# Kernel optimization log

Hardware: AMD Instinct MI355X
Metric: run time of the kernel (lower is better)

## Reference

```python
"""Hybrid streaming encoder trunk: one inference step for two request groups sharing weights.

Each layer (DEPTH layers, identical structure, separate weights):
  adaLN(c) -> shift/scale/gate for two sub-layers
  mixing sub-layer: RMSNorm, modulate, ONE combined input projection D_MODEL -> D_IN whose columns are
    partitioned into  [pool channels (512) | sgu u (512) | sgu v (512)],
    mixer A: multi-scale causal average pooling (4 channel groups, trailing windows 2/4/8/16,
             cumulative-sum form) minus the token, per-group linear map, per-channel scale
    mixer B: gMLP spatial gating unit on 128-position chunks, 4 head groups, each with its own
             lower-triangular (diagonal included) 128x128 position-mixing matrix and bias
    outputs concatenated [A | B] -> ONE output projection -> gated residual add
  channel sub-layer: RMSNorm, modulate, squared-ReLU MLP (4*D_MODEL) -> gated residual add
Final RMSNorm.

Inputs:
  x_prompt   (BATCH, SEQ, D_MODEL)          first frames of new streams, positions 0..SEQ-1
  x_sample   (DEC_BATCH, DEC_SEQ, D_MODEL)  next frames, positions PAST_LEN..PAST_LEN+DEC_SEQ-1
  state_pool (DEPTH, DEC_BATCH, POOL_KEEP, POOL_WIDTH)  last 15 pooling-input rows per layer
  c_prompt   (BATCH, D_MODEL), c_sample (DEC_BATCH, D_MODEL)  conditioning vectors
  weights (leading DEPTH axis where per layer)
Output tuple:
  y_prompt             (BATCH, SEQ, D_MODEL)
  y_sample             (DEC_BATCH, DEC_SEQ, D_MODEL)
  state_pool_prompt    (DEPTH, BATCH, POOL_KEEP, POOL_WIDTH)      pooling rows left by the prompt
  state_pool_sample    (DEPTH, DEC_BATCH, POOL_KEEP, POOL_WIDTH)  updated pooling rows of the sample group
  state_sgu_v_sample   (DEPTH, DEC_BATCH, DEC_SEQ, SGU_WIDTH)     normalised v rows of the open 128-chunk
"""
import jax, jax.numpy as jnp
from jax import lax

D_MODEL = 1024
BATCH = 16
SEQ = 4096
DEPTH = 2
DEC_BATCH = 8
DEC_SEQ = 64
PAST_LEN = 4096

D_MIX = D_MODEL
POOL_WIDTH = D_MIX // 2
POOL_GROUPS = 4
POOL_GROUP_DIM = POOL_WIDTH // POOL_GROUPS
POOL_WINDOWS = (2, 4, 8, 16)
POOL_KEEP = max(POOL_WINDOWS) - 1
SGU_WIDTH = D_MIX - POOL_WIDTH
SGU_HEADS = 4
SGU_HEAD_DIM = SGU_WIDTH // SGU_HEADS
SGU_CHUNK = 128
D_IN = POOL_WIDTH + 2 * SGU_WIDTH
D_FF = 4 * D_MODEL
N_MOD = 6
EPS = 1e-6


def rms_norm(x, g):
    xf = x.astype(jnp.float32)
    y = xf * lax.rsqrt(jnp.mean(xf * xf, axis=-1, keepdims=True) + EPS)
    return (y * g.astype(jnp.float32)).astype(x.dtype)


def layer_norm(x, g, b):
    xf = x.astype(jnp.float32)
    mu = jnp.mean(xf, axis=-1, keepdims=True)
    var = jnp.mean(jnp.square(xf - mu), axis=-1, keepdims=True)
    y = (xf - mu) * lax.rsqrt(var + EPS)
    return (y * g.astype(jnp.float32) + b.astype(jnp.float32)).astype(x.dtype)


def pool_mixer(a, prev, pos0, w_pool, scale):
    """a: (B, L, POOL_WIDTH), prev: (B, POOL_KEEP, POOL_WIDTH) earlier pooling-input rows.
    Trailing mean over window w (count = frames available) minus the token, per-group linear, scale."""
    B, L, _ = a.shape
    xp = jnp.concatenate([prev.astype(a.dtype), a], axis=1)
    xf = xp.astype(jnp.float32)
    csum = jnp.concatenate([jnp.zeros((B, 1, POOL_WIDTH), jnp.float32),
                            jnp.cumsum(xf, axis=1)], axis=1)
    pos = pos0 + jnp.arange(L, dtype=jnp.int32)
    means = []
    for g, w in enumerate(POOL_WINDOWS):
        sl = slice(g * POOL_GROUP_DIM, (g + 1) * POOL_GROUP_DIM)
        hi = csum[:, POOL_KEEP + 1:, sl]
        lo = csum[:, POOL_KEEP + 1 - w:POOL_KEEP + 1 - w + L, sl]
        cnt = jnp.minimum(pos + 1, w).astype(jnp.float32)
        means.append((hi - lo) / cnt[None, :, None])
    pooled = jnp.concatenate(means, axis=-1)
    d = (pooled - a.astype(jnp.float32)).astype(a.dtype)
    d = d.reshape(B, L, POOL_GROUPS, POOL_GROUP_DIM)
    out = jnp.einsum('blgc,gcd->blgd', d, w_pool).reshape(B, L, POOL_WIDTH) * scale
    new_prev = xp[:, -POOL_KEEP:]
    return out, new_prev


def spatial_gating(u, v, w_s, b_s):
    """u, v: (B, L, SGU_WIDTH); chunks of SGU_CHUNK positions (or one open chunk of L < SGU_CHUNK).
    out = u * (tril(W_s) v + b) per head group."""
    B, L, _ = v.shape
    T = min(L, SGU_CHUNK)
    n = L // T
    mask = jnp.tril(jnp.ones((T, T), dtype=bool))
    w = jnp.where(mask[None], w_s[:, :T, :T], jnp.zeros((), w_s.dtype))
    vh = v.reshape(B, n, T, SGU_HEADS, SGU_HEAD_DIM)
    mixed = jnp.einsum('hts,bnshc->bnthc', w, vh) + b_s[:, :T].T[None, None, :, :, None]
    return u * mixed.reshape(B, L, SGU_WIDTH)


def trunk_layer(x, c, prev_pool, pos0, w_ada, b_ada, norm_mix_g, w_in, w_pool, pool_scale,
                v_norm_g, v_norm_b, w_spatial, b_spatial, w_out, norm_ffn_g, w_ff1, w_ff2):
    mod = jax.nn.silu(c) @ w_ada + b_ada
    sh1, sc1, g1, sh2, sc2, g2 = jnp.split(mod, N_MOD, axis=-1)
    h = rms_norm(x, norm_mix_g) * (1.0 + sc1[:, None]) + sh1[:, None]
    z = h @ w_in
    a = z[..., :POOL_WIDTH]
    u = jax.nn.gelu(z[..., POOL_WIDTH:POOL_WIDTH + SGU_WIDTH], approximate=False)
    v = layer_norm(jax.nn.gelu(z[..., POOL_WIDTH + SGU_WIDTH:], approximate=False), v_norm_g, v_norm_b)
    ya, new_prev = pool_mixer(a, prev_pool, pos0, w_pool, pool_scale)
    yb = spatial_gating(u, v, w_spatial, b_spatial)
    x = x + g1[:, None] * (jnp.concatenate([ya, yb], axis=-1) @ w_out)
    h2 = rms_norm(x, norm_ffn_g) * (1.0 + sc2[:, None]) + sh2[:, None]
    f = jnp.square(jax.nn.relu(h2 @ w_ff1)) @ w_ff2
    x = x + g2[:, None] * f
    return x, new_prev, v


def setup_inputs(seed: int = 0) -> dict:
    key = jax.random.key(seed)
    ks = jax.random.split(key, 20)
    f32 = jnp.float32
    nrm = lambda k, shape: jax.random.normal(k, shape, f32)
    return {
        "x_prompt": nrm(ks[0], (BATCH, SEQ, D_MODEL)),
        "x_sample": nrm(ks[1], (DEC_BATCH, DEC_SEQ, D_MODEL)),
        "state_pool": nrm(ks[2], (DEPTH, DEC_BATCH, POOL_KEEP, POOL_WIDTH)),
        "c_prompt": nrm(ks[3], (BATCH, D_MODEL)),
        "c_sample": nrm(ks[4], (DEC_BATCH, D_MODEL)),
        "w_ada": nrm(ks[5], (DEPTH, D_MODEL, N_MOD * D_MODEL)) * (0.5 * D_MODEL ** -0.5),
        "b_ada": nrm(ks[6], (DEPTH, N_MOD * D_MODEL)) * 0.02,
        "norm_mix_g": 1.0 + 0.05 * nrm(ks[7], (DEPTH, D_MODEL)),
        "w_in": nrm(ks[8], (DEPTH, D_MODEL, D_IN)) * D_MODEL ** -0.5,
        "w_pool": nrm(ks[9], (DEPTH, POOL_GROUPS, POOL_GROUP_DIM, POOL_GROUP_DIM)) * POOL_GROUP_DIM ** -0.5,
        "pool_scale": 1.0 + 0.1 * nrm(ks[10], (DEPTH, POOL_WIDTH)),
        "v_norm_g": 1.0 + 0.05 * nrm(ks[11], (DEPTH, SGU_WIDTH)),
        "v_norm_b": 0.02 * nrm(ks[12], (DEPTH, SGU_WIDTH)),
        "w_spatial": nrm(ks[13], (DEPTH, SGU_HEADS, SGU_CHUNK, SGU_CHUNK)) * SGU_CHUNK ** -0.5,
        "b_spatial": 1.0 + 0.1 * nrm(ks[14], (DEPTH, SGU_HEADS, SGU_CHUNK)),
        "w_out": nrm(ks[15], (DEPTH, D_MIX, D_MODEL)) * D_MIX ** -0.5,
        "norm_ffn_g": 1.0 + 0.05 * nrm(ks[16], (DEPTH, D_MODEL)),
        "w_ff1": nrm(ks[17], (DEPTH, D_MODEL, D_FF)) * D_MODEL ** -0.5,
        "w_ff2": nrm(ks[18], (DEPTH, D_FF, D_MODEL)) * D_FF ** -0.5,
        "final_norm_g": 1.0 + 0.05 * nrm(ks[19], (D_MODEL,)),
    }


def reference(x_prompt, x_sample, state_pool, c_prompt, c_sample, w_ada, b_ada, norm_mix_g, w_in,
              w_pool, pool_scale, v_norm_g, v_norm_b, w_spatial, b_spatial, w_out, norm_ffn_g,
              w_ff1, w_ff2, final_norm_g):
    xp, xs = x_prompt, x_sample
    pool_p, pool_s, v_s = [], [], []
    for l in range(DEPTH):
        lw = (w_ada[l], b_ada[l], norm_mix_g[l], w_in[l], w_pool[l], pool_scale[l], v_norm_g[l],
              v_norm_b[l], w_spatial[l], b_spatial[l], w_out[l], norm_ffn_g[l], w_ff1[l], w_ff2[l])
        prev0 = jnp.zeros((xp.shape[0], POOL_KEEP, POOL_WIDTH), xp.dtype)
        xp, np_p, _ = trunk_layer(xp, c_prompt, prev0, 0, *lw)
        xs, np_s, vs = trunk_layer(xs, c_sample, state_pool[l], PAST_LEN, *lw)
        pool_p.append(np_p)
        pool_s.append(np_s)
        v_s.append(vs)
    y_prompt = rms_norm(xp, final_norm_g)
    y_sample = rms_norm(xs, final_norm_g)
    state_pool_prompt = jnp.stack(pool_p, axis=0)
    state_pool_sample = jnp.stack(pool_s, axis=0)
    state_sgu_v_sample = jnp.stack(v_s, axis=0)
    return (y_prompt, y_sample, state_pool_prompt, state_pool_sample, state_sgu_v_sample)
```

## Files before the change

kernel.hip:

```cpp
#include <hip/hip_runtime.h>
#include <hip/hip_cooperative_groups.h>
#include <cstdio>
namespace cg = cooperative_groups;

#ifndef MK_SINGLE
#define MK_SINGLE 1
#endif

#define LAS __attribute__((address_space(3)))
typedef unsigned short bf16_t;
typedef short bf16x8 __attribute__((ext_vector_type(8)));
typedef short s16x4 __attribute__((ext_vector_type(4)));
typedef float f32x4 __attribute__((ext_vector_type(4)));
typedef float f32x2 __attribute__((ext_vector_type(2)));
typedef unsigned u32x4 __attribute__((ext_vector_type(4)));
typedef unsigned u32x2 __attribute__((ext_vector_type(2)));

constexpr int D = 1024, NBP = 16, SEQ = 4096, MP = NBP * SEQ, NBS = 8, DSEQ = 64, MS = NBS * DSEQ, MT = MP + MS;
constexpr int DIN = 1536, DFF = 4096, DEPTH = 2, NBT = NBP + NBS, PW = 512, SW = 512, NMOD = 6 * D;
constexpr float EPS = 1e-6f;
constexpr int NTHREADS = 512;

constexpr size_t WS_WIN_T = 0;
constexpr size_t WS_WOUT_T = WS_WIN_T + (size_t)DEPTH * DIN * D * 2;
// ... 204 lines not shown
#pragma unroll
            for (int m = 0; m < 4; ++m) {
                const unsigned row = rowb + ai * 128 + m * 16;
                float t1 = 0.f, t2 = 0.f;
#pragma unroll
                for (int bj = 0; bj < 2; ++bj)
#pragma unroll
                    for (int n = 0; n < 2; ++n) {
                        f32x4 z = acc[ai][bj][m][n] * rstd[ai][m] + bv[bj][n];
                        if (u.pn >= 2) z = gelu4(z);
                        if (u.pn >= 4) { t1 += (z[0] + z[1]) + (z[2] + z[3]); t2 += (z[0] * z[0] + z[1] * z[1]) + (z[2] * z[2] + z[3] * z[3]); }
                        stg2(dbase, (row * 512 + colb + CO[bj][n]) * 2, pack4(z));
                    }
                s1[m] = t1; s2[m] = t2;
            }
            if (u.pn >= 4) {
#pragma unroll
                for (int m = 0; m < 4; ++m) {
                    const float a = quad_row_sum(s1[m]), b = quad_row_sum(s2[m]);
                    if (fq == 0) stf2(stv, ((rowb + ai * 128 + m * 16) * 16 + ((u.pn - 4) * 4 + wc) * 2) * 4, (f32x2){a, b});
                }
            }
        }
    }
};
struct EpiRes {
    bf16_t* XR; const float* gate;
    const float* gnext; const float* scnext;
    bf16_t* XG; float* ssq;
    __device__ __forceinline__ void operator()(const AccT& acc, const pg8::Unit& u, int wr, int wc, int fr, int fq) const {
        const int rowu = u.pm * 256 + wr * 64;
        const unsigned colb = (unsigned)(u.pn * 256 + wc * 32 + 4 * fq), rowb = (unsigned)(rowu + fr);
        const int b = batch_of(rowu);
        float ssr[8];
        f32x4 gt[2][2], gm[2][2];
        u32x2 ring[4][2][2];
#define ER_LOADROW(r_, slot_) do { const unsigned ro_ = (rowb + ((r_) >> 2) * 128 + ((r_) & 3) * 16) * D + colb; \
            _Pragma("unroll") for (int bj = 0; bj < 2; ++bj) _Pragma("unroll") for (int n = 0; n < 2; ++n) ring[slot_][bj][n] = ldg2(XR, (ro_ + CO[bj][n]) * 2); } while (0)
        ER_LOADROW(0, 0); ER_LOADROW(1, 1); ER_LOADROW(2, 2);
#pragma unroll
        for (int bj = 0; bj < 2; ++bj)
#pragma unroll
            for (int n = 0; n < 2; ++n) {
                const unsigned co = (colb + CO[bj][n]) * 4;
                gt[bj][n] = ldg4(gate + (size_t)b * NMOD, co);
                if (gnext) gm[bj][n] = ldg4(gnext, co) * (ldg4(scnext + (size_t)b * NMOD, co) + 1.0f);
                else gm[bj][n] = (f32x4){0.f, 0.f, 0.f, 0.f};
            }
#pragma unroll
        for (int r = 0; r < 8; ++r) {
            const int ai = r >> 2, m = r & 3; const unsigned row = rowb + ai * 128 + m * 16;
            if (r + 3 < 8) ER_LOADROW(r + 3, (r + 3) & 3);
            float ss = 0.f;
#pragma unroll
            for (int bj = 0; bj < 2; ++bj)
#pragma unroll
                for (int n = 0; n < 2; ++n) {
                    const unsigned eo = row * D + colb + CO[bj][n];
                    const f32x4 x1 = unpack4(ring[r & 3][bj][n]) + gt[bj][n] * acc[ai][bj][m][n];
                    stg2(XR, eo * 2, pack4(x1));
                    ss += (x1[0] * x1[0] + x1[1] * x1[1]) + (x1[2] * x1[2] + x1[3] * x1[3]);
                    if (gnext) stg2(XG, eo * 2, pack4(x1 * gm[bj][n]));
                }
            ssr[r] = ss;
        }
#undef ER_LOADROW
#pragma unroll
        for (int r = 0; r < 8; ++r) { const float t = quad_row_sum(ssr[r]); if (fq == 0) stf1(ssq, ((rowb + (r >> 2) * 128 + (r & 3) * 16) * 16 + u.pn * 4 + wc) * 4, t); }
    }
};
struct EpiFf1 {
    const float* ssq2; const float* shw; bf16_t* F1;
    __device__ __forceinline__ void operator()(const AccT& acc, const pg8::Unit& u, int wr, int wc, int fr, int fq) const {
        const int rowu = u.pm * 256 + wr * 64;
        const unsigned colb = (unsigned)(u.pn * 256 + wc * 32 + 4 * fq), rowb = (unsigned)(rowu + fr);
        const float* bias = shw + (size_t)batch_of(rowu) * DFF;
        f32x4 pp[2][4], bv[2][2];
#pragma unroll
        for (int ai = 0; ai < 2; ++ai)
#pragma unroll
            for (int m = 0; m < 4; ++m) pp[ai][m] = ldg4(ssq2, ((rowb + ai * 128 + m * 16) * 16 + fq * 4) * 4);
#pragma unroll
        for (int bj = 0; bj < 2; ++bj)
#pragma unroll
            for (int n = 0; n < 2; ++n) bv[bj][n] = ldg4(bias, (colb + CO[bj][n]) * 4);
        float rstd[2][4];
#pragma unroll
        for (int ai = 0; ai < 2; ++ai)
#pragma unroll
            for (int m = 0; m < 4; ++m) { const f32x4 p = pp[ai][m]; rstd[ai][m] = rsqrtf(quad_row_sum((p[0] + p[1]) + (p[2] + p[3])) * (1.0f / D) + EPS); }
#pragma unroll
        for (int ai = 0; ai < 2; ++ai)
#pragma unroll
            for (int m = 0; m < 4; ++m) {
                const unsigned row = rowb + ai * 128 + m * 16;
#pragma unroll
                for (int bj = 0; bj < 2; ++bj)
#pragma unroll
                    for (int n = 0; n < 2; ++n) {
                        f32x4 z = acc[ai][bj][m][n] * rstd[ai][m] + bv[bj][n];
                        z = __builtin_elementwise_max(z, (f32x4){0.f, 0.f, 0.f, 0.f}); z = z * z;
// ... 98 lines not shown
        const int l = u / NU_SH_L, r = u % NU_SH_L;
        const float* ml = mod + (size_t)l * NBT * NMOD;
        if (r < DIN / 64) gemv24_unit(c, 1, ml + 0 * D, NMOD, c.k->in[I_WIN] + (size_t)l * D * DIN, DIN, r * 64, nullptr, (float*)(c.k->ws + WS_SHWIN) + (size_t)l * NBT * DIN, DIN);
        else gemv24_unit(c, 1, ml + 3 * D, NMOD, c.k->in[I_W1] + (size_t)l * D * DFF, DFF, (r - DIN / 64) * 64, nullptr, (float*)(c.k->ws + WS_SHW1) + (size_t)l * NBT * DFF, DFF);
    }
    bf16_t* XG = (bf16_t*)(c.k->ws + WS_XG); bf16_t* XR = (bf16_t*)(c.k->ws + WS_XR); float* ssq1 = (float*)(c.k->ws + WS_SSQ1);
    const float* gm = c.k->in[I_GMIX];
    for (int rg = c.bx; rg < MT / 32; rg += c.G) {
        const int rowb = rg * 32 + c.wid * 4, b = batch_of(rowb);
        const float* sc = mod + (size_t)b * NMOD + 1 * D;
        f32x4 x[4][4], gmul[4];
#pragma unroll
        for (int r = 0; r < 4; ++r) { const int row = rowb + r;
            const float* xr = row < MP ? c.k->in[I_XP] + (size_t)row * D : c.k->in[I_XS] + (size_t)(row - MP) * D;
#pragma unroll
            for (int i = 0; i < 4; ++i) x[r][i] = *(const f32x4*)(xr + i * 256 + c.lane * 4); }
#pragma unroll
        for (int i = 0; i < 4; ++i) { const int k = i * 256 + c.lane * 4; gmul[i] = *(const f32x4*)(gm + k) * (*(const f32x4*)(sc + k) + 1.0f); }
#pragma unroll
        for (int r = 0; r < 4; ++r) {
            float ss = 0.f;
#pragma unroll
            for (int i = 0; i < 4; ++i) { const f32x4 v = x[r][i]; ss += (v[0] * v[0] + v[1] * v[1]) + (v[2] * v[2] + v[3] * v[3]);
                *(u32x2*)(XG + (size_t)(rowb + r) * D + i * 256 + c.lane * 4) = pack4(v * gmul[i]);
                *(u32x2*)(XR + (size_t)(rowb + r) * D + i * 256 + c.lane * 4) = pack4(v); }
            ss = wave_sum(ss);
            if (c.lane < 16) ssq1[(size_t)(rowb + r) * 16 + c.lane] = c.lane == 0 ? ss : 0.f;
        }
    }
}
constexpr int TP = 272;
__device__ __forceinline__ void unpack8(u32x4 v, float* f) { f[0] = bflo(v.x); f[1] = bfhi(v.x); f[2] = bflo(v.y); f[3] = bfhi(v.y); f[4] = bflo(v.z); f[5] = bfhi(v.z); f[6] = bflo(v.w); f[7] = bfhi(v.w); }
__device__ __forceinline__ u32x4 pack8(const float* f) { u32x4 w; w.x = cvt_pk_bf16(f[0], f[1]); w.y = cvt_pk_bf16(f[2], f[3]); w.z = cvt_pk_bf16(f[4], f[5]); w.w = cvt_pk_bf16(f[6], f[7]); return w; }
__device__ void phase_mixer(const Ctx& c, int l) {
    LAS unsigned char* tA = c.lds; LAS unsigned char* tB = c.lds + 128 * TP; LAS unsigned char* tX = c.lds + 256 * TP;
    unsigned char* ws = c.k->ws; float* outp = c.k->out;
    const bf16_t* Ab = (const bf16_t*)(ws + WS_A); const bf16_t* Ub = (const bf16_t*)(ws + WS_U); const bf16_t* GVb = (const bf16_t*)(ws + WS_GV);
    bf16_t* CAT = (bf16_t*)(ws + WS_CAT); const float* stv = (const float*)(ws + WS_STV);
    const bf16_t* WpT = (const bf16_t*)(ws + WS_WP_T) + (size_t)l * 4 * 128 * 128;
    const bf16_t* Wsp = (const bf16_t*)(ws + WS_WSP) + (size_t)l * 4 * 128 * 128;
    const int lane = c.lane, wid = c.wid, i15 = lane & 15, kq = lane >> 4, c8 = c.tid & 15, r0 = c.tid >> 4;
    constexpr int NCH = MP / 128 + NBS;
    for (int u = c.bx; u < NCH * 8; u += c.G) {
        const int ct = u >> 3, j = (u + (u >> 8)) & 7;
        const bool samp = ct >= MP / 128;
        const int sb = ct - MP / 128;
        const int row0 = samp ? MP + sb * DSEQ : ct * 128, nrows = samp ? DSEQ : 128, bm = samp ? NBP + sb : (ct >> 5), tseq0 = samp ? SEQ : (ct & 31) * 128;
        const int ntb = nrows >> 4;
        bf16_t* const cbase = CAT + (size_t)row0 * D + (j < 4 ? j * 128 : 512 + (j - 4) * 128) + 16 * wid + 4 * kq;
        __syncthreads();
        if (j < 4) {
            const int g = j, w = 2 << g;
            {
                u32x4 wv[4], xv[5];
#pragma unroll
                for (int i = 0; i < 4; ++i) wv[i] = *(const u32x4*)(WpT + ((size_t)g * 128 + r0 + 32 * i) * 128 + c8 * 8);
                const bf16_t* ap = Ab + (size_t)row0 * PW + g * 128 + c8 * 8;
#pragma unroll
                for (int i = 0; i < 5; ++i) {
                    const int rr = r0 + 32 * i, t = rr - 15;
                    xv[i] = (u32x4){0u, 0u, 0u, 0u};
                    if (rr < 143 && t < nrows) {
                        if (t >= 0 || (!samp && tseq0 > 0)) xv[i] = *(const u32x4*)(ap + (ptrdiff_t)t * PW);
                        else if (samp) { const float* sp = c.k->in[I_SPOOL] + (((size_t)l * NBS + sb) * 15 + rr) * PW + g * 128 + c8 * 8;
                            const f32x4 p0 = *(const f32x4*)sp, p1 = *(const f32x4*)(sp + 4);
                            xv[i].x = cvt_pk_bf16(p0[0], p0[1]); xv[i].y = cvt_pk_bf16(p0[2], p0[3]); xv[i].z = cvt_pk_bf16(p1[0], p1[1]); xv[i].w = cvt_pk_bf16(p1[2], p1[3]); }
                    }
                }
#pragma unroll
                for (int i = 0; i < 4; ++i) *(LAS u32x4*)(tB + (r0 + 32 * i) * TP + c8 * 16) = wv[i];
#pragma unroll
                for (int i = 0; i < 5; ++i) { const int rr = r0 + 32 * i; if (rr < 143) *(LAS u32x4*)(tX + rr * TP + c8 * 16) = xv[i]; }
            }
            __syncthreads();
#pragma unroll 1
            for (int i = 0; i < 4; ++i) {
                const int t = r0 + 32 * i;
                if (t < nrows) {
                    const LAS unsigned char* xp0 = tX + (t + 15) * TP + c8 * 16;
                    float a0[8], s[8], tmp[8];
                    unpack8(*(const LAS u32x4*)xp0, a0);
#pragma unroll
                    for (int k = 0; k < 8; ++k) s[k] = a0[k];
#pragma unroll 2
                    for (int jj = 1; jj < w; ++jj) { unpack8(*(const LAS u32x4*)(xp0 - jj * TP), tmp);
#pragma unroll
                        for (int k = 0; k < 8; ++k) s[k] += tmp[k]; }
                    const int pos1 = tseq0 + t + 1; const float inv = 1.0f / (float)(pos1 < w ? pos1 : w);
                    float dd[8];
#pragma unroll
                    for (int k = 0; k < 8; ++k) dd[k] = s[k] * inv - a0[k];
                    *(LAS u32x4*)(tA + t * TP + c8 * 16) = pack8(dd);
                    float* so = nullptr;
                    if (!samp && (ct & 31) == 31 && t >= 113) so = outp + OUT_SPP + (((size_t)l * NBP + bm) * 15 + (t - 113)) * PW + g * 128 + c8 * 8;
                    if (samp && t >= 49) so = outp + OUT_SPS + (((size_t)l * NBS + sb) * 15 + (t - 49)) * PW + g * 128 + c8 * 8;
                    if (so) { *(f32x4*)so = (f32x4){a0[0], a0[1], a0[2], a0[3]}; *(f32x4*)(so + 4) = (f32x4){a0[4], a0[5], a0[6], a0[7]}; }
                }
            }
            __syncthreads();
            f32x4 acc[8];
#pragma unroll
            for (int tb = 0; tb < 8; ++tb) acc[tb] = (f32x4){0.f, 0.f, 0.f, 0.f};
#pragma unroll
            for (int kk = 0; kk < 4; ++kk) {
                const bf16x8 bf = *(const LAS bf16x8*)(tB + (16 * wid + i15) * TP + kk * 64 + kq * 16);
#pragma unroll
                for (int tb = 0; tb < 8; ++tb) if (tb < ntb) {
                    const bf16x8 af = *(const LAS bf16x8*)(tA + (16 * tb + i15) * TP + kk * 64 + kq * 16);
                    acc[tb] = __builtin_amdgcn_mfma_f32_16x16x32_bf16(bf, af, acc[tb], 0, 0, 0); }
            }
#pragma unroll
            for (int tb = 0; tb < 8; ++tb) if (tb < ntb) *(u32x2*)(cbase + (size_t)(16 * tb + i15) * D) = pack4(acc[tb]);
        } else {
            const int h = j - 4;
            u32x2 uu[8]; float bsv[8];
            {
                u32x4 wv[4], gvv[4]; float sv[4];
#pragma unroll
                for (int i = 0; i < 4; ++i) wv[i] = *(const u32x4*)(Wsp + ((size_t)h * 128 + r0 + 32 * i) * 128 + c8 * 8);
#pragma unroll
                for (int i = 0; i < 4; ++i) {
                    const int sr = r0 + 32 * i; gvv[i] = (u32x4){0u, 0u, 0u, 0u}; sv[i] = 0.f;
                    if (sr < nrows) { const int row = row0 + sr; gvv[i] = *(const u32x4*)(GVb + (size_t)row * SW + h * 128 + c8 * 8); sv[i] = stv[(size_t)row * 16 + c8]; }
                }
                const float* vg = c.k->in[I_VG] + l * SW + h * 128 + c8 * 8; const float* vb = c.k->in[I_VB] + l * SW + h * 128 + c8 * 8;
                const f32x4 g0 = *(const f32x4*)vg, g1 = *(const f32x4*)(vg + 4), b0 = *(const f32x4*)vb, b1 = *(const f32x4*)(vb + 4);
#pragma unroll
                for (int tb = 0; tb < 8; ++tb) { uu[tb] = (u32x2){0u, 0u}; bsv[tb] = 0.f;
                    if (tb < ntb) { uu[tb] = *(const u32x2*)(Ub + (size_t)(row0 + 16 * tb + i15) * SW + h * 128 + 16 * wid + 4 * kq);
                                    bsv[tb] = c.k->in[I_BSP][((size_t)l * 4 + h) * 128 + 16 * tb + i15]; } }
#pragma unroll
                for (int i = 0; i < 4; ++i) *(LAS u32x4*)(tA + (r0 + 32 * i) * TP + c8 * 16) = wv[i];
#pragma unroll
                for (int i = 0; i < 4; ++i) {
                    const int sr = r0 + 32 * i;
                    float sx = sv[i]; sx += __shfl_xor(sx, 2); sx += __shfl_xor(sx, 4); sx += __shfl_xor(sx, 8);
                    const float so_ = __shfl_xor(sx, 1);
                    const float sum = (c8 & 1) ? so_ : sx, sq = (c8 & 1) ? sx : so_;
                    u32x4 outv = (u32x4){0u, 0u, 0u, 0u};
                    if (sr < nrows) {
                        float gvf[8]; unpack8(gvv[i], gvf);
                        const float mean = sum * (1.0f / SW); float var = sq * (1.0f / SW) - mean * mean; var = var < 0.f ? 0.f : var;
                        const float rstd = rsqrtf(var + EPS);
                        float vl[8];
#pragma unroll
                        for (int k = 0; k < 4; ++k) { vl[k] = (gvf[k] - mean) * rstd * g0[k] + b0[k]; vl[4 + k] = (gvf[4 + k] - mean) * rstd * g1[k] + b1[k]; }
                        if (samp) { float* so = outp + OUT_SV + (((size_t)l * NBS + sb) * DSEQ + sr) * SW + h * 128 + c8 * 8;
                            *(f32x4*)so = (f32x4){vl[0], vl[1], vl[2], vl[3]}; *(f32x4*)(so + 4) = (f32x4){vl[4], vl[5], vl[6], vl[7]}; }
                        outv = pack8(vl);
                    }
                    *(LAS u32x4*)(tB + sr * TP + c8 * 16) = outv;
                }
            }
            __syncthreads();
            f32x4 acc[8];
#pragma unroll
            for (int tb = 0; tb < 8; ++tb) acc[tb] = (f32x4){0.f, 0.f, 0.f, 0.f};
            const int q = i15 >> 2, p = lane & 3;
#pragma unroll
            for (int kk = 0; kk < 4; ++kk) {
                LAS unsigned char* vp = tB + (32 * kk + 8 * kq + q) * TP + (16 * wid + 4 * p) * 2;
                const s16x4 lo = __builtin_amdgcn_ds_read_tr16_b64_v4i16((LAS s16x4*)vp);
                const s16x4 hi = __builtin_amdgcn_ds_read_tr16_b64_v4i16((LAS s16x4*)(vp + 4 * TP));
                const bf16x8 vf = __builtin_shufflevector(lo, hi, 0, 1, 2, 3, 4, 5, 6, 7);
#pragma unroll
                for (int tb = 0; tb < 8; ++tb) if (tb >= 2 * kk && tb < ntb) {
                    const bf16x8 af = *(const LAS bf16x8*)(tA + (16 * tb + i15) * TP + kk * 64 + kq * 16);
                    acc[tb] = __builtin_amdgcn_mfma_f32_16x16x32_bf16(vf, af, acc[tb], 0, 0, 0); }
            }
#pragma unroll
            for (int tb = 0; tb < 8; ++tb) if (tb < ntb) {
                f32x4 o = acc[tb]; const u32x2 w2 = uu[tb]; const float bs = bsv[tb];
                o = (f32x4){bflo(w2.x) * (o[0] + bs), bfhi(w2.x) * (o[1] + bs), bflo(w2.y) * (o[2] + bs), bfhi(w2.y) * (o[3] + bs)};
                *(u32x2*)(cbase + (size_t)(16 * tb + i15) * D) = pack4(o);
            }
        }
    }
}
template <class Epi>
__device__ __forceinline__ void sample_gemm(const Ctx& c, const bf16_t* A, int lda, const bf16_t* Bt, int ldb, int N, int K, const Epi& E) {
    LAS unsigned char* tA = c.lds; LAS unsigned char* tB = c.lds + 128 * TP; LAS float* red = (LAS float*)(c.lds + 256 * TP);
    const int lane = c.lane, wid = c.wid, i15 = lane & 15, kq = lane >> 4, c8 = c.tid & 15, r0 = c.tid >> 4;
    const int ntn = N >> 7, ntiles = NBS * ntn, nks = K >> 7;
    for (int tile = c.bx; tile < ntiles; tile += c.G) {
        const int sb = tile / ntn, n0 = (tile - sb * ntn) * 128;
        const bf16_t* ap = A + (size_t)(MP + sb * DSEQ + r0) * lda + c8 * 8;
        const bf16_t* bp = Bt + (size_t)(n0 + r0) * ldb + c8 * 8;
        u32x4 ra[2], rb[4];
#pragma unroll
        for (int i = 0; i < 2; ++i) ra[i] = *(const u32x4*)(ap + (size_t)(32 * i) * lda);
#pragma unroll
        for (int i = 0; i < 4; ++i) rb[i] = *(const u32x4*)(bp + (size_t)(32 * i) * ldb);
        f32x4 acc[4];
#pragma unroll
        for (int tb = 0; tb < 4; ++tb) acc[tb] = (f32x4){0.f, 0.f, 0.f, 0.f};
#pragma unroll 1
        for (int ks = 0; ks < nks; ++ks) {
            __syncthreads();
#pragma unroll
            for (int i = 0; i < 2; ++i) *(LAS u32x4*)(tA + (r0 + 32 * i) * TP + c8 * 16) = ra[i];
#pragma unroll
            for (int i = 0; i < 4; ++i) *(LAS u32x4*)(tB + (r0 + 32 * i) * TP + c8 * 16) = rb[i];
            __syncthreads();
            if (ks + 1 < nks) {
#pragma unroll
// ... 172 lines not shown
    if (threadIdx.x == 0) {
        unsigned* bar = b.bar;
        __builtin_amdgcn_s_waitcnt(0);
        unsigned nloc = b.st[0], nx = b.st[1];
        if (nloc == 0u) { xcd_barrier_complete(bar, b.x, nloc, nx); b.st[0] = nloc; b.st[1] = nx; }
        const unsigned old = xb_add(&bar[XB_XSUB(b.x)], 1u);
        const unsigned gen = old / nloc;
        if (old + 1u == (gen + 1u) * nloc) {
            __builtin_amdgcn_fence(__ATOMIC_RELEASE, "agent");
            asm volatile("s_waitcnt vmcnt(0)" ::: "memory");
            const unsigned og = xb_add(&bar[XB_TOP], 1u);
            const unsigned tg = og / nx;
            if (og + 1u == (tg + 1u) * nx) xb_add(&bar[XB_TOPGEN], 1u);
            else XB_SPIN(xb_ld(&bar[XB_TOPGEN]) == tg, bar);
            __builtin_amdgcn_fence(__ATOMIC_ACQUIRE, "agent");
            xb_add(&bar[XB_XGEN(b.x)], 1u);
            asm volatile("s_waitcnt vmcnt(0)" ::: "memory");
        } else {
            XB_SPIN(xb_ld(&bar[XB_XGEN(b.x)]) == gen, bar);
            __builtin_amdgcn_fence(__ATOMIC_ACQUIRE, "agent");
            asm volatile("s_waitcnt vmcnt(0)" ::: "memory");
        }
    }
    __syncthreads();
}


constexpr int NPHASE = 2 + 5 * DEPTH + 1;
__global__ void __launch_bounds__(NTHREADS, 2) mk_fwd(Params p) {
    __shared__ __attribute__((aligned(16))) unsigned char shm[pg8::STAGE_BYTES + 16];
    cg::grid_group grid = cg::this_grid();
    if (threadIdx.x < 4) ((LAS unsigned*)((LAS unsigned char*)shm + pg8::STAGE_BYTES))[threadIdx.x] = 0u;
    __syncthreads();
    XcdBarrier xbar = xcd_barrier_post((unsigned*)(p.ws + WS_BAR), (volatile LAS unsigned*)((LAS unsigned char*)shm + pg8::STAGE_BYTES));
    Ctx c;
    c.k = kargs(); c.lds = (LAS unsigned char*)shm;
    c.tid = threadIdx.x; c.lane = c.tid & 63; c.wid = __builtin_amdgcn_readfirstlane(c.tid >> 6); c.G = gridDim.x; c.bx = blockIdx.x;
#ifndef PHMASK
#define PHMASK 0xffff
#endif
#define PHON(k) ((PHMASK >> (k)) & 1)
#ifndef DUPMASK
#define DUPMASK 0
#endif
#define DUPN(k) (((DUPMASK >> (k)) & 1) ? 2 : 1)
    for (int ph = p.ph_lo; ph < p.ph_hi; ++ph) {
        { int t_ = threadIdx.x; asm volatile("" : "+v"(t_)); c.tid = t_; c.lane = t_ & 63; c.wid = __builtin_amdgcn_readfirstlane(t_ >> 6); c.k = kargs(); }
        unsigned char* ws = c.k->ws;
        const float* mod = (const float*)(ws + WS_MOD);
        if (ph == 0) { for (int r_ = 0; r_ < DUPN(0); ++r_) phase_init0(c); }
        else if (ph == 1) { for (int r_ = 0; r_ < DUPN(1); ++r_) phase_init1(c); }
        else if (ph == NPHASE - 1) { if (PHON(7)) phase_final(c); }
        else {
            const int l = (ph - 2) / 5, s = (ph - 2) % 5;
            const float* modl = mod + (size_t)l * NBT * NMOD;
            pg8::StaticOrder S;
            if (s == 0 && PHON(2)) {
                pg8::Gemm g{(const bf16_t*)(ws + WS_XG), (const bf16_t*)(ws + WS_WIN_T) + (size_t)l * DIN * D, MP, DIN, D}; S.init(MP, DIN, c.G, c.bx);
                { EpiInS Es{(const float*)(ws + WS_SSQ1), (const float*)(ws + WS_SHWIN) + (size_t)l * NBT * DIN, (bf16_t*)(ws + WS_A), (bf16_t*)(ws + WS_U), (bf16_t*)(ws + WS_GV), (float*)(ws + WS_STV)};
                  sample_gemm<EpiInS>(c, g.A, D, g.Bt, D, DIN, D, Es); }
                EpiIn E{(const float*)(ws + WS_SSQ1), (const float*)(ws + WS_SHWIN) + (size_t)l * NBT * DIN, (bf16_t*)(ws + WS_A), (bf16_t*)(ws + WS_U), (bf16_t*)(ws + WS_GV), (float*)(ws + WS_STV)};
                for (int r_ = 0; r_ < DUPN(2); ++r_) pg8::gemm_phase<EpiIn>(c.lds, g, S, E);
            } else if (s == 1 && PHON(3)) {
                for (int r_ = 0; r_ < DUPN(3); ++r_) phase_mixer(c, l);
            } else if (s == 2 && PHON(4)) {
                pg8::Gemm g{(const bf16_t*)(ws + WS_CAT), (const bf16_t*)(ws + WS_WOUT_T) + (size_t)l * D * D, MP, D, D}; S.init(MP, D, c.G, c.bx);
                { EpiResS Es{(bf16_t*)(ws + WS_XR), modl + 2 * D, c.k->in[I_GFFN] + l * D, modl + 4 * D, (bf16_t*)(ws + WS_XG), (float*)(ws + WS_SSQ2)};
                  sample_gemm<EpiResS>(c, g.A, D, g.Bt, D, D, D, Es); }
                EpiRes E{(bf16_t*)(ws + WS_XR), modl + 2 * D, c.k->in[I_GFFN] + l * D, modl + 4 * D, (bf16_t*)(ws + WS_XG), (float*)(ws + WS_SSQ2)};
                pg8::gemm_phase<EpiRes>(c.lds, g, S, E);
            } else if (s == 3 && PHON(5)) {
                pg8::Gemm g{(const bf16_t*)(ws + WS_XG), (const bf16_t*)(ws + WS_W1_T) + (size_t)l * DFF * D, MP, DFF, D}; S.init(MP, DFF, c.G, c.bx);
                { EpiFf1S Es{(const float*)(ws + WS_SSQ2), (const float*)(ws + WS_SHW1) + (size_t)l * NBT * DFF, (bf16_t*)(ws + WS_F1)};
                  sample_gemm<EpiFf1S>(c, g.A, D, g.Bt, D, DFF, D, Es); }
                EpiFf1 E{(const float*)(ws + WS_SSQ2), (const float*)(ws + WS_SHW1) + (size_t)l * NBT * DFF, (bf16_t*)(ws + WS_F1)};
                for (int r_ = 0; r_ < DUPN(5); ++r_) pg8::gemm_phase<EpiFf1>(c.lds, g, S, E);
            } else if (s == 4 && PHON(6)) {
                pg8::Gemm g{(const bf16_t*)(ws + WS_F1), (const bf16_t*)(ws + WS_W2_T) + (size_t)l * D * DFF, MP, D, DFF}; S.init(MP, D, c.G, c.bx);
                const bool more = (l + 1 < DEPTH);
                { EpiResS Es{(bf16_t*)(ws + WS_XR), modl + 5 * D, more ? c.k->in[I_GMIX] + (l + 1) * D : nullptr, mod + (size_t)(more ? l + 1 : l) * NBT * NMOD + 1 * D,
                             (bf16_t*)(ws + WS_XG), (float*)(ws + WS_SSQ1)};
                  sample_gemm<EpiResS>(c, g.A, DFF, g.Bt, DFF, D, DFF, Es); }
                EpiRes E{(bf16_t*)(ws + WS_XR), modl + 5 * D, more ? c.k->in[I_GMIX] + (l + 1) * D : nullptr, mod + (size_t)(more ? l + 1 : l) * NBT * NMOD + 1 * D,
                         (bf16_t*)(ws + WS_XG), (float*)(ws + WS_SSQ1)};
                pg8::gemm_phase<EpiRes>(c.lds, g, S, E);
            }
        }
        if (ph + 1 < p.ph_hi) { if (p.ph_hi > NPHASE) grid.sync(); else xcd_barrier(xbar); }
    }
}

extern "C" void kernel_launch(void* const* d_in, const int* in_sizes, int n_in, void* d_out, int out_size, void* d_ws, size_t ws_size, hipStream_t stream) {
    static int grid_blocks = 0;
    if (!grid_blocks) {
        int dev = 0, cus = 0, per_cu = 0;
        hipGetDevice(&dev);
        hipDeviceGetAttribute(&cus, hipDeviceAttributeMultiprocessorCount, dev);
        hipOccupancyMaxActiveBlocksPerMultiprocessor(&per_cu, mk_fwd, NTHREADS, 0);
        if (per_cu < 1) per_cu = 1;
        if (per_cu > 1) per_cu = 1;
        grid_blocks = cus * per_cu;
        if (n_in != 20 || ws_size < WS_END) fprintf(stderr, "kernel_launch: unexpected n_in %d / ws_size %zu (need %zu)\n", n_in, ws_size, (size_t)WS_END);
    }
    Params p{};
    for (int i = 0; i < 20; ++i) p.in[i] = (const float*)d_in[i];
    p.out = (float*)d_out; p.ws = (unsigned char*)d_ws;
#if MK_SINGLE
    (void)hipMemsetAsync((unsigned char*)d_ws + WS_BAR, 0, WS_BAR_BYTES, stream);
    p.ph_lo = 0; p.ph_hi = NPHASE;
    { void* args[] = {&p};
      hipError_t e = hipLaunchCooperativeKernel((void*)mk_fwd, dim3(grid_blocks), dim3(NTHREADS), args, 0, stream);
      if (e != hipSuccess) fprintf(stderr, "cooperative launch failed: %s (grid %d)\n", hipGetErrorString(e), grid_blocks); }
#else
    for (int ph = 0; ph < NPHASE; ++ph) {
        p.ph_lo = ph; p.ph_hi = ph + 1;
        void* args[] = {&p};
        hipError_t e = hipLaunchCooperativeKernel((void*)mk_fwd, dim3(grid_blocks), dim3(NTHREADS), args, 0, stream);
        if (e != hipSuccess) { fprintf(stderr, "cooperative launch failed: %s (grid %d, phase %d)\n", hipGetErrorString(e), grid_blocks, ph); break; }
    }
#endif
}
// ... 1 lines not shown
```

Measured before the change: 4.014 ms.

## Prefetch next mixer unit's global loads during current unit's MFMA compute

Restructures the mixer phase loop so that the global loads for the next work unit (weights, pooling inputs, SGU v/u rows, biases) are issued into registers right after the LDS staging barrier and overlap with the current unit's matrix compute. The residual epilogue shrinks its prefetch ring from 4 to 3 rows and reduces and stores the per-row sum of squares inside the row loop, so it no longer keeps an 8-entry array live. The barrier state is now rebuilt at each phase boundary instead of being held across the whole kernel. Together these aim to hide mixer load latency and cut register pressure, at the cost of keeping more prefetch registers live during the MFMA loop.

```diff
diff --git a/kernel.hip b/kernel.hip
--- a/kernel.hip
+++ b/kernel.hip
@@ -260,12 +260,11 @@
         const int rowu = u.pm * 256 + wr * 64;
         const unsigned colb = (unsigned)(u.pn * 256 + wc * 32 + 4 * fq), rowb = (unsigned)(rowu + fr);
         const int b = batch_of(rowu);
-        float ssr[8];
         f32x4 gt[2][2], gm[2][2];
-        u32x2 ring[4][2][2];
+        u32x2 ring[3][2][2];
 #define ER_LOADROW(r_, slot_) do { const unsigned ro_ = (rowb + ((r_) >> 2) * 128 + ((r_) & 3) * 16) * D + colb; \
             _Pragma("unroll") for (int bj = 0; bj < 2; ++bj) _Pragma("unroll") for (int n = 0; n < 2; ++n) ring[slot_][bj][n] = ldg2(XR, (ro_ + CO[bj][n]) * 2); } while (0)
-        ER_LOADROW(0, 0); ER_LOADROW(1, 1); ER_LOADROW(2, 2);
+        ER_LOADROW(0, 0); ER_LOADROW(1, 1);
 #pragma unroll
         for (int bj = 0; bj < 2; ++bj)
 #pragma unroll
@@ -278,23 +277,22 @@
 #pragma unroll
         for (int r = 0; r < 8; ++r) {
             const int ai = r >> 2, m = r & 3; const unsigned row = rowb + ai * 128 + m * 16;
-            if (r + 3 < 8) ER_LOADROW(r + 3, (r + 3) & 3);
+            if (r + 2 < 8) ER_LOADROW(r + 2, (r + 2) % 3);
             float ss = 0.f;
 #pragma unroll
             for (int bj = 0; bj < 2; ++bj)
 #pragma unroll
                 for (int n = 0; n < 2; ++n) {
                     const unsigned eo = row * D + colb + CO[bj][n];
-                    const f32x4 x1 = unpack4(ring[r & 3][bj][n]) + gt[bj][n] * acc[ai][bj][m][n];
+                    const f32x4 x1 = unpack4(ring[r % 3][bj][n]) + gt[bj][n] * acc[ai][bj][m][n];
                     stg2(XR, eo * 2, pack4(x1));
                     ss += (x1[0] * x1[0] + x1[1] * x1[1]) + (x1[2] * x1[2] + x1[3] * x1[3]);
                     if (gnext) stg2(XG, eo * 2, pack4(x1 * gm[bj][n]));
                 }
-            ssr[r] = ss;
+            ss = quad_row_sum(ss);
+            if (fq == 0) stf1(ssq, (row * 16 + u.pn * 4 + wc) * 4, ss);
         }
 #undef ER_LOADROW
-#pragma unroll
-        for (int r = 0; r < 8; ++r) { const float t = quad_row_sum(ssr[r]); if (fq == 0) stf1(ssq, ((rowb + (r >> 2) * 128 + (r & 3) * 16) * 16 + u.pn * 4 + wc) * 4, t); }
     }
 };
 struct EpiFf1 {
@@ -459,46 +457,72 @@
 constexpr int TP = 272;
 __device__ __forceinline__ void unpack8(u32x4 v, float* f) { f[0] = bflo(v.x); f[1] = bfhi(v.x); f[2] = bflo(v.y); f[3] = bfhi(v.y); f[4] = bflo(v.z); f[5] = bfhi(v.z); f[6] = bflo(v.w); f[7] = bfhi(v.w); }
 __device__ __forceinline__ u32x4 pack8(const float* f) { u32x4 w; w.x = cvt_pk_bf16(f[0], f[1]); w.y = cvt_pk_bf16(f[2], f[3]); w.z = cvt_pk_bf16(f[4], f[5]); w.w = cvt_pk_bf16(f[6], f[7]); return w; }
+struct MU { int ct, j, sb, row0, nrows, bm, tseq0; bool samp; };
+__device__ __forceinline__ MU mu_of(int u) {
+    MU m; m.ct = u >> 3; m.j = (u + (u >> 8)) & 7;
+    m.samp = m.ct >= MP / 128; m.sb = m.ct - MP / 128;
+    m.row0 = m.samp ? MP + m.sb * DSEQ : m.ct * 128; m.nrows = m.samp ? DSEQ : 128; m.bm = m.samp ? NBP + m.sb : (m.ct >> 5); m.tseq0 = m.samp ? SEQ : (m.ct & 31) * 128;
+    return m;
+}
+__device__ __forceinline__ void mix_prefetch(const Ctx& c, int l, const MU& m, u32x4 (&wv)[4], u32x4 (&dv)[5], float (&sv)[4], u32x2 (&uu)[8], float (&bsv)[8], f32x4 (&gb)[4]) {
+    unsigned char* ws = c.k->ws;
+    const int lane = c.lane, wid = c.wid, i15 = lane & 15, kq = lane >> 4, c8 = c.tid & 15, r0 = c.tid >> 4;
+    if (m.j < 4) {
+        const int g = m.j;
+        const bf16_t* WpT = (const bf16_t*)(ws + WS_WP_T) + (size_t)l * 4 * 128 * 128;
+#pragma unroll
+        for (int i = 0; i < 4; ++i) wv[i] = *(const u32x4*)(WpT + ((size_t)g * 128 + r0 + 32 * i) * 128 + c8 * 8);
+        const bf16_t* ap = (const bf16_t*)(ws + WS_A) + (size_t)m.row0 * PW + g * 128 + c8 * 8;
+#pragma unroll
+        for (int i = 0; i < 5; ++i) {
+            const int rr = r0 + 32 * i, t = rr - 15;
+            dv[i] = (u32x4){0u, 0u, 0u, 0u};
+            if (rr < 143 && t < m.nrows) {
+                if (t >= 0 || (!m.samp && m.tseq0 > 0)) dv[i] = *(const u32x4*)(ap + (ptrdiff_t)t * PW);
+                else if (m.samp) { const float* sp = c.k->in[I_SPOOL] + (((size_t)l * NBS + m.sb) * 15 + rr) * PW + g * 128 + c8 * 8;
+                    const f32x4 p0 = *(const f32x4*)sp, p1 = *(const f32x4*)(sp + 4);
+                    dv[i].x = cvt_pk_bf16(p0[0], p0[1]); dv[i].y = cvt_pk_bf16(p0[2], p0[3]); dv[i].z = cvt_pk_bf16(p1[0], p1[1]); dv[i].w = cvt_pk_bf16(p1[2], p1[3]); }
+            }
+        }
+    } else {
+        const int h = m.j - 4, ntb = m.nrows >> 4;
+        const bf16_t* Wsp = (const bf16_t*)(ws + WS_WSP) + (size_t)l * 4 * 128 * 128;
+        const bf16_t* GVb = (const bf16_t*)(ws + WS_GV); const bf16_t* Ub = (const bf16_t*)(ws + WS_U); const float* stv = (const float*)(ws + WS_STV);
+#pragma unroll
+        for (int i = 0; i < 4; ++i) wv[i] = *(const u32x4*)(Wsp + ((size_t)h * 128 + r0 + 32 * i) * 128 + c8 * 8);
+#pragma unroll
+        for (int i = 0; i < 4; ++i) {
+            const int sr = r0 + 32 * i; dv[i] = (u32x4){0u, 0u, 0u, 0u}; sv[i] = 0.f;
+            if (sr < m.nrows) { const int row = m.row0 + sr; dv[i] = *(const u32x4*)(GVb + (size_t)row * SW + h * 128 + c8 * 8); sv[i] = stv[(size_t)row * 16 + c8]; }
+        }
+        const float* vg = c.k->in[I_VG] + l * SW + h * 128 + c8 * 8; const float* vb = c.k->in[I_VB] + l * SW + h * 128 + c8 * 8;
+        gb[0] = *(const f32x4*)vg; gb[1] = *(const f32x4*)(vg + 4); gb[2] = *(const f32x4*)vb; gb[3] = *(const f32x4*)(vb + 4);
+#pragma unroll
+        for (int tb = 0; tb < 8; ++tb) { uu[tb] = (u32x2){0u, 0u}; bsv[tb] = 0.f;
+            if (tb < ntb) { uu[tb] = *(const u32x2*)(Ub + (size_t)(m.row0 + 16 * tb + i15) * SW + h * 128 + 16 * wid + 4 * kq);
+                            bsv[tb] = c.k->in[I_BSP][((size_t)l * 4 + h) * 128 + 16 * tb + i15]; } }
+    }
+}
 __device__ void phase_mixer(const Ctx& c, int l) {
     LAS unsigned char* tA = c.lds; LAS unsigned char* tB = c.lds + 128 * TP; LAS unsigned char* tX = c.lds + 256 * TP;
-    unsigned char* ws = c.k->ws; float* outp = c.k->out;
-    const bf16_t* Ab = (const bf16_t*)(ws + WS_A); const bf16_t* Ub = (const bf16_t*)(ws + WS_U); const bf16_t* GVb = (const bf16_t*)(ws + WS_GV);
-    bf16_t* CAT = (bf16_t*)(ws + WS_CAT); const float* stv = (const float*)(ws + WS_STV);
-    const bf16_t* WpT = (const bf16_t*)(ws + WS_WP_T) + (size_t)l * 4 * 128 * 128;
-    const bf16_t* Wsp = (const bf16_t*)(ws + WS_WSP) + (size_t)l * 4 * 128 * 128;
+    float* outp = c.k->out;
+    bf16_t* CAT = (bf16_t*)(c.k->ws + WS_CAT);
     const int lane = c.lane, wid = c.wid, i15 = lane & 15, kq = lane >> 4, c8 = c.tid & 15, r0 = c.tid >> 4;
-    constexpr int NCH = MP / 128 + NBS;
-    for (int u = c.bx; u < NCH * 8; u += c.G) {
-        const int ct = u >> 3, j = (u + (u >> 8)) & 7;
-        const bool samp = ct >= MP / 128;
-        const int sb = ct - MP / 128;
-        const int row0 = samp ? MP + sb * DSEQ : ct * 128, nrows = samp ? DSEQ : 128, bm = samp ? NBP + sb : (ct >> 5), tseq0 = samp ? SEQ : (ct & 31) * 128;
-        const int ntb = nrows >> 4;
+    constexpr int NU = (MP / 128 + NBS) * 8;
+    u32x4 wv[4], dv[5]; float sv[4]; u32x2 uu[8]; float bsv[8]; f32x4 gb[4];
+    if (c.bx < NU) { const MU m0 = mu_of(c.bx); mix_prefetch(c, l, m0, wv, dv, sv, uu, bsv, gb); }
+    for (int u = c.bx; u < NU; u += c.G) {
+        const MU m = mu_of(u);
+        const int j = m.j, nrows = m.nrows, ntb = nrows >> 4, row0 = m.row0;
         bf16_t* const cbase = CAT + (size_t)row0 * D + (j < 4 ? j * 128 : 512 + (j - 4) * 128) + 16 * wid + 4 * kq;
+        u32x2 uc[8]; float bc[8];
         __syncthreads();
         if (j < 4) {
             const int g = j, w = 2 << g;
-            {
-                u32x4 wv[4], xv[5];
-#pragma unroll
-                for (int i = 0; i < 4; ++i) wv[i] = *(const u32x4*)(WpT + ((size_t)g * 128 + r0 + 32 * i) * 128 + c8 * 8);
-                const bf16_t* ap = Ab + (size_t)row0 * PW + g * 128 + c8 * 8;
-#pragma unroll
-                for (int i = 0; i < 5; ++i) {
-                    const int rr = r0 + 32 * i, t = rr - 15;
-                    xv[i] = (u32x4){0u, 0u, 0u, 0u};
-                    if (rr < 143 && t < nrows) {
-                        if (t >= 0 || (!samp && tseq0 > 0)) xv[i] = *(const u32x4*)(ap + (ptrdiff_t)t * PW);
-                        else if (samp) { const float* sp = c.k->in[I_SPOOL] + (((size_t)l * NBS + sb) * 15 + rr) * PW + g * 128 + c8 * 8;
-                            const f32x4 p0 = *(const f32x4*)sp, p1 = *(const f32x4*)(sp + 4);
-                            xv[i].x = cvt_pk_bf16(p0[0], p0[1]); xv[i].y = cvt_pk_bf16(p0[2], p0[3]); xv[i].z = cvt_pk_bf16(p1[0], p1[1]); xv[i].w = cvt_pk_bf16(p1[2], p1[3]); }
-                    }
-                }
-#pragma unroll
-                for (int i = 0; i < 4; ++i) *(LAS u32x4*)(tB + (r0 + 32 * i) * TP + c8 * 16) = wv[i];
-#pragma unroll
-                for (int i = 0; i < 5; ++i) { const int rr = r0 + 32 * i; if (rr < 143) *(LAS u32x4*)(tX + rr * TP + c8 * 16) = xv[i]; }
-            }
+#pragma unroll
+            for (int i = 0; i < 4; ++i) *(LAS u32x4*)(tB + (r0 + 32 * i) * TP + c8 * 16) = wv[i];
+#pragma unroll
+            for (int i = 0; i < 5; ++i) { const int rr = r0 + 32 * i; if (rr < 143) *(LAS u32x4*)(tX + rr * TP + c8 * 16) = dv[i]; }
             __syncthreads();
 #pragma unroll 1
             for (int i = 0; i < 4; ++i) {
@@ -513,21 +537,50 @@
                     for (int jj = 1; jj < w; ++jj) { unpack8(*(const LAS u32x4*)(xp0 - jj * TP), tmp);
 #pragma unroll
                         for (int k = 0; k < 8; ++k) s[k] += tmp[k]; }
-                    const int pos1 = tseq0 + t + 1; const float inv = 1.0f / (float)(pos1 < w ? pos1 : w);
+                    const int pos1 = m.tseq0 + t + 1; const float inv = 1.0f / (float)(pos1 < w ? pos1 : w);
                     float dd[8];
 #pragma unroll
                     for (int k = 0; k < 8; ++k) dd[k] = s[k] * inv - a0[k];
                     *(LAS u32x4*)(tA + t * TP + c8 * 16) = pack8(dd);
                     float* so = nullptr;
-                    if (!samp && (ct & 31) == 31 && t >= 113) so = outp + OUT_SPP + (((size_t)l * NBP + bm) * 15 + (t - 113)) * PW + g * 128 + c8 * 8;
-                    if (samp && t >= 49) so = outp + OUT_SPS + (((size_t)l * NBS + sb) * 15 + (t - 49)) * PW + g * 128 + c8 * 8;
+                    if (!m.samp && (m.ct & 31) == 31 && t >= 113) so = outp + OUT_SPP + (((size_t)l * NBP + m.bm) * 15 + (t - 113)) * PW + g * 128 + c8 * 8;
+                    if (m.samp && t >= 49) so = outp + OUT_SPS + (((size_t)l * NBS + m.sb) * 15 + (t - 49)) * PW + g * 128 + c8 * 8;
                     if (so) { *(f32x4*)so = (f32x4){a0[0], a0[1], a0[2], a0[3]}; *(f32x4*)(so + 4) = (f32x4){a0[4], a0[5], a0[6], a0[7]}; }
                 }
             }
-            __syncthreads();
-            f32x4 acc[8];
-#pragma unroll
-            for (int tb = 0; tb < 8; ++tb) acc[tb] = (f32x4){0.f, 0.f, 0.f, 0.f};
+        } else {
+            const int h = j - 4;
+#pragma unroll
+            for (int tb = 0; tb < 8; ++tb) { uc[tb] = uu[tb]; bc[tb] = bsv[tb]; }
+#pragma unroll
+            for (int i = 0; i < 4; ++i) *(LAS u32x4*)(tA + (r0 + 32 * i) * TP + c8 * 16) = wv[i];
+#pragma unroll
+            for (int i = 0; i < 4; ++i) {
+                const int sr = r0 + 32 * i;
+                float sx = sv[i]; sx += __shfl_xor(sx, 2); sx += __shfl_xor(sx, 4); sx += __shfl_xor(sx, 8);
+                const float so_ = __shfl_xor(sx, 1);
+                const float sum = (c8 & 1) ? so_ : sx, sq = (c8 & 1) ? sx : so_;
+                u32x4 outv = (u32x4){0u, 0u, 0u, 0u};
+                if (sr < nrows) {
+                    float gvf[8]; unpack8(dv[i], gvf);
+                    const float mean = sum * (1.0f / SW); float var = sq * (1.0f / SW) - mean * mean; var = var < 0.f ? 0.f : var;
+                    const float rstd = rsqrtf(var + EPS);
+                    float vl[8];
+#pragma unroll
+                    for (int k = 0; k < 4; ++k) { vl[k] = (gvf[k] - mean) * rstd * gb[0][k] + gb[2][k]; vl[4 + k] = (gvf[4 + k] - mean) * rstd * gb[1][k] + gb[3][k]; }
+                    if (m.samp) { float* so = outp + OUT_SV + (((size_t)l * NBS + m.sb) * DSEQ + sr) * SW + h * 128 + c8 * 8;
+                        *(f32x4*)so = (f32x4){vl[0], vl[1], vl[2], vl[3]}; *(f32x4*)(so + 4) = (f32x4){vl[4], vl[5], vl[6], vl[7]}; }
+                    outv = pack8(vl);
+                }
+                *(LAS u32x4*)(tB + sr * TP + c8 * 16) = outv;
+            }
+        }
+        __syncthreads();
+        if (u + c.G < NU) { const MU mn = mu_of(u + c.G); mix_prefetch(c, l, mn, wv, dv, sv, uu, bsv, gb); }
+        f32x4 acc[8];
+#pragma unroll
+        for (int tb = 0; tb < 8; ++tb) acc[tb] = (f32x4){0.f, 0.f, 0.f, 0.f};
+        if (j < 4) {
 #pragma unroll
             for (int kk = 0; kk < 4; ++kk) {
                 const bf16x8 bf = *(const LAS bf16x8*)(tB + (16 * wid + i15) * TP + kk * 64 + kq * 16);
@@ -539,50 +592,6 @@
 #pragma unroll
             for (int tb = 0; tb < 8; ++tb) if (tb < ntb) *(u32x2*)(cbase + (size_t)(16 * tb + i15) * D) = pack4(acc[tb]);
         } else {
-            const int h = j - 4;
-            u32x2 uu[8]; float bsv[8];
-            {
-                u32x4 wv[4], gvv[4]; float sv[4];
-#pragma unroll
-                for (int i = 0; i < 4; ++i) wv[i] = *(const u32x4*)(Wsp + ((size_t)h * 128 + r0 + 32 * i) * 128 + c8 * 8);
-#pragma unroll
-                for (int i = 0; i < 4; ++i) {
-                    const int sr = r0 + 32 * i; gvv[i] = (u32x4){0u, 0u, 0u, 0u}; sv[i] = 0.f;
-                    if (sr < nrows) { const int row = row0 + sr; gvv[i] = *(const u32x4*)(GVb + (size_t)row * SW + h * 128 + c8 * 8); sv[i] = stv[(size_t)row * 16 + c8]; }
-                }
-                const float* vg = c.k->in[I_VG] + l * SW + h * 128 + c8 * 8; const float* vb = c.k->in[I_VB] + l * SW + h * 128 + c8 * 8;
-                const f32x4 g0 = *(const f32x4*)vg, g1 = *(const f32x4*)(vg + 4), b0 = *(const f32x4*)vb, b1 = *(const f32x4*)(vb + 4);
-#pragma unroll
-                for (int tb = 0; tb < 8; ++tb) { uu[tb] = (u32x2){0u, 0u}; bsv[tb] = 0.f;
-                    if (tb < ntb) { uu[tb] = *(const u32x2*)(Ub + (size_t)(row0 + 16 * tb + i15) * SW + h * 128 + 16 * wid + 4 * kq);
-                                    bsv[tb] = c.k->in[I_BSP][((size_t)l * 4 + h) * 128 + 16 * tb + i15]; } }
-#pragma unroll
-                for (int i = 0; i < 4; ++i) *(LAS u32x4*)(tA + (r0 + 32 * i) * TP + c8 * 16) = wv[i];
-#pragma unroll
-                for (int i = 0; i < 4; ++i) {
-                    const int sr = r0 + 32 * i;
-                    float sx = sv[i]; sx += __shfl_xor(sx, 2); sx += __shfl_xor(sx, 4); sx += __shfl_xor(sx, 8);
-                    const float so_ = __shfl_xor(sx, 1);
-                    const float sum = (c8 & 1) ? so_ : sx, sq = (c8 & 1) ? sx : so_;
-                    u32x4 outv = (u32x4){0u, 0u, 0u, 0u};
-                    if (sr < nrows) {
-                        float gvf[8]; unpack8(gvv[i], gvf);
-                        const float mean = sum * (1.0f / SW); float var = sq * (1.0f / SW) - mean * mean; var = var < 0.f ? 0.f : var;
-                        const float rstd = rsqrtf(var + EPS);
-                        float vl[8];
-#pragma unroll
-                        for (int k = 0; k < 4; ++k) { vl[k] = (gvf[k] - mean) * rstd * g0[k] + b0[k]; vl[4 + k] = (gvf[4 + k] - mean) * rstd * g1[k] + b1[k]; }
-                        if (samp) { float* so = outp + OUT_SV + (((size_t)l * NBS + sb) * DSEQ + sr) * SW + h * 128 + c8 * 8;
-                            *(f32x4*)so = (f32x4){vl[0], vl[1], vl[2], vl[3]}; *(f32x4*)(so + 4) = (f32x4){vl[4], vl[5], vl[6], vl[7]}; }
-                        outv = pack8(vl);
-                    }
-                    *(LAS u32x4*)(tB + sr * TP + c8 * 16) = outv;
-                }
-            }
-            __syncthreads();
-            f32x4 acc[8];
-#pragma unroll
-            for (int tb = 0; tb < 8; ++tb) acc[tb] = (f32x4){0.f, 0.f, 0.f, 0.f};
             const int q = i15 >> 2, p = lane & 3;
 #pragma unroll
             for (int kk = 0; kk < 4; ++kk) {
@@ -597,7 +606,7 @@
             }
 #pragma unroll
             for (int tb = 0; tb < 8; ++tb) if (tb < ntb) {
-                f32x4 o = acc[tb]; const u32x2 w2 = uu[tb]; const float bs = bsv[tb];
+                f32x4 o = acc[tb]; const u32x2 w2 = uc[tb]; const float bs = bc[tb];
                 o = (f32x4){bflo(w2.x) * (o[0] + bs), bfhi(w2.x) * (o[1] + bs), bflo(w2.y) * (o[2] + bs), bfhi(w2.y) * (o[3] + bs)};
                 *(u32x2*)(cbase + (size_t)(16 * tb + i15) * D) = pack4(o);
             }
@@ -836,7 +845,7 @@
     cg::grid_group grid = cg::this_grid();
     if (threadIdx.x < 4) ((LAS unsigned*)((LAS unsigned char*)shm + pg8::STAGE_BYTES))[threadIdx.x] = 0u;
     __syncthreads();
-    XcdBarrier xbar = xcd_barrier_post((unsigned*)(p.ws + WS_BAR), (volatile LAS unsigned*)((LAS unsigned char*)shm + pg8::STAGE_BYTES));
+    (void)xcd_barrier_post((unsigned*)(p.ws + WS_BAR), (volatile LAS unsigned*)((LAS unsigned char*)shm + pg8::STAGE_BYTES));
     Ctx c;
     c.k = kargs(); c.lds = (LAS unsigned char*)shm;
     c.tid = threadIdx.x; c.lane = c.tid & 63; c.wid = __builtin_amdgcn_readfirstlane(c.tid >> 6); c.G = gridDim.x; c.bx = blockIdx.x;
@@ -890,7 +899,7 @@
                 pg8::gemm_phase<EpiRes>(c.lds, g, S, E);
             }
         }
-        if (ph + 1 < p.ph_hi) { if (p.ph_hi > NPHASE) grid.sync(); else xcd_barrier(xbar); }
+        if (ph + 1 < p.ph_hi) { if (p.ph_hi > NPHASE) grid.sync(); else { XcdBarrier xb; xb.bar = (unsigned*)(c.k->ws + WS_BAR); xb.x = xb_xcc_id(); xb.st = (volatile LAS unsigned*)(c.lds + pg8::STAGE_BYTES); xcd_barrier(xb); } }
     }
 }
 
```

Result: no change. 3.989 ms (-0.6%).
